# Kernel tuning notes

Measured on AMD Instinct MI355X. Metric: run time of the kernel, lower is better.

## Reference

```python
import math, functools
import numpy as np
import jax
import jax.numpy as jnp
from jax import lax

D_MODEL = 1024
BATCH = 2
SEQ = 8192
DEPTH = 2
DEC_BATCH = 128
DEC_SEQ = 4
PAST_LEN = 2048
PAGE_SIZE = 128

MIX_WIDTH = D_MODEL // 2
N_BRANCH = 3
NSA_HEADS = 8
NSA_HD = MIX_WIDTH // NSA_HEADS
NSA_KV = 2
NSA_GRP = NSA_HEADS // NSA_KV
CMP_LEN = 32
CMP_STRIDE = 16
CMP_HIDDEN = 64
SEL_LEN = 64
SEL_TOPK = 16
WINDOW = 512
Q_BLOCK = 128
FORCE_BONUS = 1000.0
GDN_HEADS = 4
GDN_HD = MIX_WIDTH // GDN_HEADS
CONV_W = 4
GDN_CHUNK = 64
RET_HEADS = 4
RET_HD = MIX_WIDTH // RET_HEADS
RET_CHUNK = 128
ROPE_BASE = 10000.0
D_FF = 4 * D_MODEL
PLE_DIM = 256
EPS = 1e-6
NEG = -1e30
IN_SIZES = (NSA_HEADS * NSA_HD, 6 * NSA_KV * NSA_HD, 3 * NSA_HEADS,
            3 * MIX_WIDTH, GDN_HEADS, GDN_HEADS, MIX_WIDTH,
            3 * MIX_WIDTH, MIX_WIDTH, N_BRANCH * D_MODEL)
IN_COLS = sum(IN_SIZES)


def rmsnorm(x, g):
    xf = x.astype(jnp.float32)
    y = xf * lax.rsqrt(jnp.mean(xf * xf, axis=-1, keepdims=True) + EPS)
    return (y * g.astype(jnp.float32)).astype(x.dtype)


def l2norm(x):
    return x * lax.rsqrt(jnp.sum(x * x, axis=-1, keepdims=True) + EPS)


def masked_softmax(s, mask):
    s = jnp.where(mask, s.astype(jnp.float32), NEG)
    return jax.nn.softmax(s, axis=-1) * jnp.any(mask, axis=-1, keepdims=True)


def to_chunks(x, c):
    b, t = x.shape[:2]
    x = x.reshape(b, t // c, c, *x.shape[2:])
    return jnp.swapaxes(jnp.moveaxis(x, 1, 0), 2, 3)


def from_chunks(x):
    x = jnp.moveaxis(jnp.swapaxes(x, 2, 3), 0, 1)
    return x.reshape(x.shape[0], -1, *x.shape[3:])


def rotary(x, pos):
    half = x.shape[-1] // 2
    inv = ROPE_BASE ** (-jnp.linspace(0.0, 1.0, half, dtype=jnp.float32))
    ang = pos.astype(jnp.float32)[:, None] * inv[None, :]
    cos = jnp.cos(ang)[None, :, None, :]
    sin = jnp.sin(ang)[None, :, None, :]
    xf = x.astype(jnp.float32)
    x1, x2 = xf[..., :half], xf[..., half:]
    return jnp.concatenate([x1 * cos - x2 * sin, x2 * cos + x1 * sin], axis=-1)


def compress(k, pe, w1, w2):
    b, t = k.shape[:2]
    nsub = t // CMP_STRIDE
    sub = k[:, :nsub * CMP_STRIDE].reshape(b, nsub, CMP_STRIDE, NSA_KV, NSA_HD)
    blocks = jnp.concatenate([sub[:, :-1], sub[:, 1:]], axis=2) + pe[:, None, :]
    flat = jnp.swapaxes(blocks, 2, 3).reshape(b, nsub - 1, NSA_KV, CMP_LEN * NSA_HD)
    return jax.nn.gelu(flat @ w1) @ w2


def nsa_core(q, q_pos, kc, vc, ks, vs, kw, vw, kw_pos, g):
    bsz, tq = q.shape[:2]
    scale = NSA_HD ** -0.5
    qg = q.reshape(bsz, tq, NSA_KV, NSA_GRP, NSA_HD)
    nc, ns = kc.shape[1], ks.shape[1]
    c_start = jnp.arange(nc) * CMP_STRIDE
    m_c = (c_start[None, :] + CMP_LEN - 1) <= q_pos[:, None]
    p_c = masked_softmax(jnp.einsum('btgjd,bngd->btgjn', qg, kc) * scale, m_c[None, :, None, None, :])
    o_c = jnp.einsum('btgjn,bngd->btgjd', p_c.astype(vc.dtype), vc)
    blk = jnp.arange(ns)
    overlap = ((c_start[:, None] < (blk[None, :] + 1) * SEL_LEN)
               & (blk[None, :] * SEL_LEN < c_start[:, None] + CMP_LEN)).astype(jnp.float32)
    imp = jnp.einsum('btgn,ns->btgs', jnp.sum(p_c, axis=3), overlap)
    valid = blk[None, :] * SEL_LEN <= q_pos[:, None]
    cur = q_pos[:, None] // SEL_LEN
    forced = (blk[None, :] == 0) | (blk[None, :] == cur) | (blk[None, :] == cur - 1)
    score = jnp.where(valid[None, :, None, :], imp + jnp.where(forced, FORCE_BONUS, 0.0)[None, :, None, :], NEG)
    _, idx = lax.top_k(score, min(SEL_TOPK, ns))
    sel_ok = jnp.take_along_axis(jnp.broadcast_to(valid[None, :, None, :], score.shape), idx, axis=-1)
    bi = jnp.arange(bsz)[:, None, None, None]
    gi = jnp.arange(NSA_KV)[None, None, :, None]
    kb = ks[bi, idx, :, gi, :]
    vb = vs[bi, idx, :, gi, :]
    kpos = idx[..., None] * SEL_LEN + jnp.arange(SEL_LEN)
    m_s = sel_ok[..., None] & (kpos <= q_pos[None, :, None, None, None])
    s_s = jnp.einsum('btgjd,btgkld->btgjkl', qg, kb) * scale
    p_s = masked_softmax(s_s.reshape(bsz, tq, NSA_KV, NSA_GRP, -1), m_s.reshape(bsz, tq, NSA_KV, 1, -1))
    o_s = jnp.einsum('btgjkl,btgkld->btgjd', p_s.reshape(s_s.shape).astype(vb.dtype), vb)
    m_w = ((kw_pos[None, :] <= q_pos[:, None]) & (kw_pos[None, :] > q_pos[:, None] - WINDOW)
           & (kw_pos[None, :] >= 0))
    p_w = masked_softmax(jnp.einsum('btgjd,bwgd->btgjw', qg, kw) * scale, m_w[None, :, None, None, :])
    o_w = jnp.einsum('btgjw,bwgd->btgjd', p_w.astype(vw.dtype), vw)
    gg = g.reshape(bsz, tq, NSA_KV, NSA_GRP, 3)
    o = gg[..., 0:1] * o_c + gg[..., 1:2] * o_s + gg[..., 2:3] * o_w
    return o.reshape(bsz, tq, NSA_HEADS * NSA_HD)


def nsa_prompt(q, kv, kvw, g, cmp_pe, cmp_w1, cmp_w2):
    bsz, t = q.shape[:2]
    kc = compress(kv[:, :, 0], cmp_pe[0], cmp_w1[0], cmp_w2[0])
    vc = compress(kv[:, :, 1], cmp_pe[1], cmp_w1[1], cmp_w2[1])
    ks = kv[:, :, 2].reshape(bsz, t // SEL_LEN, SEL_LEN, NSA_KV, NSA_HD)
    vs = kv[:, :, 3].reshape(bsz, t // SEL_LEN, SEL_LEN, NSA_KV, NSA_HD)
    win_pad = jnp.pad(kvw, ((0, 0), (WINDOW, 0), (0, 0), (0, 0), (0, 0)))
    span = WINDOW + Q_BLOCK

    def one_block(blk):
        s0 = blk * Q_BLOCK
        qb = lax.dynamic_slice_in_dim(q, s0, Q_BLOCK, axis=1)
        gb = lax.dynamic_slice_in_dim(g, s0, Q_BLOCK, axis=1)
        wb = lax.dynamic_slice_in_dim(win_pad, s0, span, axis=1)
        q_pos = s0 + jnp.arange(Q_BLOCK)
        kw_pos = s0 - WINDOW + jnp.arange(span)
        return nsa_core(qb, q_pos, kc, vc, ks, vs, wb[:, :, 0], wb[:, :, 1], kw_pos, gb)

    out = lax.map(one_block, jnp.arange(t // Q_BLOCK))
    out = jnp.moveaxis(out, 0, 1).reshape(bsz, t, NSA_HEADS * NSA_HD)
    return out, kv, kvw[:, t - min(WINDOW, t):]


def nsa_sample(q, kv, kvw, g, cache_kv, page_table, cache_win, cmp_pe, cmp_w1, cmp_w2):
    bsz, t = q.shape[:2]
    past = cache_kv[page_table].reshape(bsz, -1, 4, NSA_KV, NSA_HD).astype(kv.dtype)
    full = jnp.concatenate([past, kv], axis=1)
    tk = full.shape[1]
    kc = compress(full[:, :, 0], cmp_pe[0], cmp_w1[0], cmp_w2[0])
    vc = compress(full[:, :, 1], cmp_pe[1], cmp_w1[1], cmp_w2[1])
    ns = -(-tk // SEL_LEN)
    sel = jnp.pad(full[:, :, 2:4], ((0, 0), (0, ns * SEL_LEN - tk), (0, 0), (0, 0), (0, 0)))
    sel = sel.reshape(bsz, ns, SEL_LEN, 2, NSA_KV, NSA_HD)
    win = jnp.concatenate([cache_win.astype(kvw.dtype), kvw], axis=1)
    wk = cache_win.shape[1]
    kw_pos = PAST_LEN - wk + jnp.arange(wk + t)
    q_pos = PAST_LEN + jnp.arange(t)
    out = nsa_core(q, q_pos, kc, vc, sel[:, :, :, 0], sel[:, :, :, 1], win[:, :, 0], win[:, :, 1], kw_pos, g)
    return out, kv, win[:, win.shape[1] - min(WINDOW, tk):]


def causal_conv(x, prev, w):
    t = x.shape[1]
    xp = jnp.concatenate([prev.astype(x.dtype), x], axis=1)
    y = sum(xp[:, j:j + t] * w[j] for j in range(CONV_W))
    return y, xp[:, t:]


def gated_delta(q, k, v, beta, g, s0):
    c = GDN_CHUNK if q.shape[1] % GDN_CHUNK == 0 else q.shape[1]
    incl = jnp.tril(jnp.ones((c, c), bool))
    strict = jnp.tril(jnp.ones((c, c), bool), -1)
    eye = jnp.eye(c, dtype=jnp.float32)

    def step(s, inp):
        qc, kc, vc, bc, gc = inp
        gcum = jnp.cumsum(gc, axis=-1)
        diff = gcum[..., :, None] - gcum[..., None, :]
        decay = jnp.where(incl, jnp.exp(jnp.where(incl, diff, 0.0)), 0.0)
        a = jnp.where(strict, jnp.einsum('bhik,bhjk->bhij', kc, kc) * decay * bc[..., :, None], 0.0)
        rhs = jnp.concatenate([vc * bc[..., None], kc * (bc * jnp.exp(gcum))[..., None]], axis=-1)
        sol = lax.linalg.triangular_solve(eye + a, rhs, left_side=True, lower=True, unit_diagonal=True)
        u, w = sol[..., :GDN_HD], sol[..., GDN_HD:]
        v_new = u - jnp.einsum('bhik,bhkv->bhiv', w, s)
        qk = jnp.einsum('bhik,bhjk->bhij', qc, kc) * decay
        o = (jnp.einsum('bhik,bhkv->bhiv', qc * jnp.exp(gcum)[..., None], s)
             + jnp.einsum('bhij,bhjv->bhiv', qk, v_new))
        glast = gcum[..., -1:]
        s = s * jnp.exp(glast)[..., None] + jnp.einsum('bhjk,bhjv->bhkv', kc * jnp.exp(glast - gcum)[..., None], v_new)
        return s, o

    s, o = lax.scan(step, s0, tuple(to_chunks(a_, c) for a_ in (q, k, v, beta, g)))
    return from_chunks(o), s


def gdn_branch(qkv, a_in, b_in, z, conv_prev, s0, conv_w, a_log, dt_bias, norm_g):
    bsz, t, _ = qkv.shape
    y, conv_state = causal_conv(qkv, conv_prev, conv_w)
    y = jax.nn.silu(y).astype(jnp.float32)
    q, k, v = jnp.split(y, 3, axis=-1)
    shp = (bsz, t, GDN_HEADS, GDN_HD)
    q = l2norm(q.reshape(shp)) * (GDN_HD ** -0.5)
    k = l2norm(k.reshape(shp))
    v = v.reshape(shp)
    beta = jax.nn.sigmoid(b_in.astype(jnp.float32))
    g = -jnp.exp(a_log.astype(jnp.float32)) * jax.nn.softplus(a_in.astype(jnp.float32) + dt_bias.astype(jnp.float32))
    o, s = gated_delta(q, k, v, beta, g, s0.astype(jnp.float32))
    o = rmsnorm(o, norm_g) * jax.nn.silu(z.astype(jnp.float32).reshape(shp))
    return o.reshape(bsz, t, MIX_WIDTH).astype(qkv.dtype), conv_state, s


def retention(qkv, gate, pos, s0):
# ... rest of the reference not shown
```

## Files before the change

### kernel.hip

```cpp
#include <hip/hip_runtime.h>
#include <cstdio>
#include <cstdint>
namespace pg8 {
#define PG8_LAS __attribute__((address_space(3)))
typedef unsigned short bf16_t;
typedef short bf16x8 __attribute__((ext_vector_type(8)));
typedef float f32x4 __attribute__((ext_vector_type(4)));
typedef unsigned u32x4 __attribute__((ext_vector_type(4)));
constexpr int BM = 256, BK = 64, HALF = 128, HTB = HALF * BK * 2  , STAGE_BYTES = 8 * HTB, NXCD = 8, WGM = 8;

__host__ __device__ __forceinline__ int lds_byte(int r, int c) { const int st = (r >> 4) * 2 + (c >> 5), rr = r & 15, cc = c & 31, ob = rr * 64 + cc * 2; return st * 1024 + (ob ^ (((ob >> 9) & 1) << 5)); }
__host__ __device__ __forceinline__ void stage_rc(int b, int& R, int& C) { const int st = b / 1024, sb = b % 1024, swz = sb ^ (((sb >> 9) & 1) << 5); R = (st >> 1) * 16 + swz / 64; C = (st & 1) * 32 + (swz % 64) / 2; }
__host__ __device__ __forceinline__ int perm32(int rho) { const int n = rho >> 4, i = rho & 15; return 8 * (i >> 2) + 4 * n + (i & 3); }

struct Unit { int pm, pn; };
struct Gemm { const bf16_t* A; const bf16_t* Bt; int M, N, K; int lda, ldb; int a_shift, a_off; };

struct StaticOrder {
    int nM, nN, nwg, G, c;
    __host__ __device__ void init(int M, int N, int G_, int c_) { nM = M / BM; nN = N / BM; nwg = nM * nN; G = G_; c = c_; }
    __host__ __device__ bool next(int i, Unit& u) const {
        const long L = (long)i * G + c; if (L >= nwg) return false;
        int wgid = (int)L; { const int q = nwg / NXCD, r = nwg % NXCD, xcd = wgid % NXCD, off = wgid / NXCD; wgid = (xcd < r ? xcd * (q + 1) : r * (q + 1) + (xcd - r) * q) + off; }
        const int nig = WGM * nN, gid = wgid / nig, fm = gid * WGM, gsz = (nM - fm) < WGM ? (nM - fm) : WGM;
// ... 393 lines not shown
    gu32* ctl;
    int tid, lane, wave, G, bid;
};
DI bf16x8 ld_frag_g(const bf16* p) { return __builtin_bit_cast(bf16x8, *(const v4u*)p); }
DI bf16x8 ld_frag_l(const LAS unsigned char* p) { return *(const LAS bf16x8*)p; }
DI f32x4 mfma16(bf16x8 a, bf16x8 b, f32x4 c) { return __builtin_amdgcn_mfma_f32_16x16x32_bf16(a, b, c, 0, 0, 0); }
DI bf16x8 pack_frag(const f32x4 a, const f32x4 b) { return __builtin_bit_cast(bf16x8, pack8(a, b)); }
DI int lane_id() { int l; asm volatile("v_mbcnt_lo_u32_b32 %0, -1, 0\n\tv_mbcnt_hi_u32_b32 %0, -1, %0" : "=v"(l)); return l; }
DI Frame fresh(const Frame& F0) {
    Frame F = F0; int w = F0.wave, g = F0.G, b = F0.bid; asm volatile("" : "+s"(w), "+s"(g), "+s"(b));
    int l = lane_id(); asm volatile("" : "+v"(l));
    unsigned lb = (unsigned)(uintptr_t)F0.lds; asm volatile("" : "+s"(lb)); F.lds = (LAS unsigned char*)(uintptr_t)lb;
    F.wave = w; F.lane = l; F.tid = w * 64 + l; F.G = g; F.bid = b; return F;
}
#define GRID_BAR() do { XcdBarrier b_; b_.bar = (unsigned*)((gu32*)(KWS() + WS_CTL) + CW_BAR); b_.x = xb_xcc_id(); b_.st = (volatile LAS unsigned*)(F.lds + MISC_OFF) + 8; \
    const Frame Fb_ = fresh(F); xcd_barrier(b_, Fb_.tid == 0); } while (0)
DI int win_colmap(int j) {
    if (j < 1280) return j; if (j < 2816) return j + 24; if (j < 8448) return j + 32; if (j < 8472) return j - 8448 + 1280; if (j < 8480) return j - 8472 + 2840; return -1;
}
DI void tr_item(const float* W, int ldw, int k0, int srccol, bf16* WT, size_t dst_row0, int ldt, int kdst0, int nrep, int krep, LAS float* scr, int lane) {
#pragma unroll 8
    for (int i = 0; i < 32; ++i) { const int kk = 2 * i + (lane >> 5); scr[kk * 33 + (lane & 31)] = (srccol >= 0) ? W[(size_t)(k0 + kk) * ldw + srccol] : 0.f; }
    LDS_WAIT(); asm volatile("" ::: "memory");
    const int c = lane & 7;
#pragma unroll
    for (int j = 0; j < 4; ++j) { const int n = (lane >> 3) + 8 * j; const LAS float* s = scr + (8 * c) * 33 + n;
        v4u o; o.x = pk2(s[0 * 33], s[1 * 33]); o.y = pk2(s[2 * 33], s[3 * 33]); o.z = pk2(s[4 * 33], s[5 * 33]); o.w = pk2(s[6 * 33], s[7 * 33]);
        for (int r = 0; r < nrep; ++r) *(v4u*)(WT + (dst_row0 + n) * (size_t)ldt + kdst0 + r * krep + 8 * c) = o; }
    LDS_WAIT(); asm volatile("" ::: "memory");
}
DI void p0_prologue(Frame& F) {
    LAS float* scr = (LAS float*)(F.lds + F.wave * 16384);
    const int gw = F.bid * NWAVES + F.wave, NGW = F.G * NWAVES, lane = F.lane;
    unsigned char* ws = KWS();
    constexpr int I_A = 16 * 272, I_B = 3 * 8 * 32, I_C = 16 * 32, I_D = 16 * 128, I_E = 64 * 32, I_F = 4 * 32, I_G = 16 * 32, I_H = 2 * 32 * 2, I_I = 2 * 2;
    constexpr int I_L = I_A + I_B + I_C + I_D + I_E + I_F + I_G + I_H + I_I;
    for (int it = gw; it < 2 * I_L; it += NGW) {
        const int l = it / I_L; int r = it % I_L;
        if (r < I_A) { const int kb = r / 272, nb = r % 272; tr_item(KIN(11) + (size_t)l * DM * 8480, 8480, 64 * kb, win_colmap(32 * nb + (lane & 31)), (bf16*)(ws + WS_WIN + l * SZ_WIN), 32 * nb, DM, 64 * kb, 1, 0, scr, lane); continue; } r -= I_A;
        if (r < I_B) { const int b = r / 256, kb = (r % 256) / 32, nb = r % 32; tr_item(KIN(19) + (size_t)(l * 3 + b) * 512 * DM, DM, 64 * kb, 32 * nb + (lane & 31), (bf16*)(ws + WS_WBR + l * SZ_WBR), b * 1024 + 32 * nb, 512, 64 * kb, 1, 0, scr, lane); continue; } r -= I_B;
        if (r < I_C) { const int kb = r / 32, nb = r % 32; tr_item(KIN(20) + (size_t)l * DM * DM, DM, 64 * kb, 32 * nb + (lane & 31), (bf16*)(ws + WS_WO3 + l * SZ_WO3), 32 * nb, 3072, 64 * kb, 3, 1024, scr, lane); continue; } r -= I_C;
        if (r < I_D) { const int kb = r / 128, nb = r % 128; tr_item(KIN(22) + (size_t)l * DM * DFF, DFF, 64 * kb, 32 * nb + (lane & 31), (bf16*)(ws + WS_WUP + l * SZ_WUP), 32 * nb, DM, 64 * kb, 1, 0, scr, lane); continue; } r -= I_D;
        if (r < I_E) { const int kb = r / 32, nb = r % 32; tr_item(KIN(23) + (size_t)l * DFF * DM, DM, 64 * kb, 32 * nb + (lane & 31), (bf16*)(ws + WS_WDN + l * SZ_WDN), 32 * nb, DFF, 64 * kb, 1, 0, scr, lane); continue; } r -= I_E;
        if (r < I_F) { const int kb = r / 32, nb = r % 32; tr_item(KIN(24) + (size_t)l * PLE * DM, DM, 64 * kb, 32 * nb + (lane & 31), (bf16*)(ws + WS_WPL + l * SZ_WPL), 32 * nb, PLE, 64 * kb, 1, 0, scr, lane); continue; } r -= I_F;
        if (r < I_G) { const int kb = r / 32, nb = r % 32; tr_item(KIN(25) + (size_t)l * DM * DM, DM, 64 * kb, 32 * nb + (lane & 31), (bf16*)(ws + WS_WPG + l * SZ_WPG), 32 * nb, DM, 64 * kb, 1, 0, scr, lane); continue; } r -= I_G;
        if (r < I_H) { const int kv = r / 64, kb = (r % 64) / 2, nb = r % 2; tr_item(KIN(13) + (size_t)(l * 2 + kv) * 2048 * 64, 64, 64 * kb, 32 * nb + (lane & 31), (bf16*)(ws + WS_W1T + l * SZ_W1T) + (size_t)kv * 64 * 2048, 32 * nb, 2048, 64 * kb, 1, 0, scr, lane); continue; } r -= I_H;
        { const int kv = r / 2, nb = r % 2; tr_item(KIN(14) + (size_t)(l * 2 + kv) * 64 * 64, 64, 0, 32 * nb + (lane & 31), (bf16*)(ws + WS_W2T + l * SZ_W2T) + (size_t)kv * 64 * 64, 32 * nb, 64, 0, 1, 0, scr, lane); }
    }
    float* XR = (float*)(ws + WS_XR); bf16* XGA = (bf16*)(ws + WS_XGA); float* SSA = (float*)(ws + WS_SSA); bf16* P16 = (bf16*)(ws + WS_P16);
    const float* g0 = KIN(10);
    for (int row = gw; row < MROWS; row += NGW) {
        const float* xs = (row < MP) ? KIN(0) + (size_t)row * DM : KIN(1) + (size_t)(row - MP) * DM;
        float ss = 0.f;
#pragma unroll
        for (int j = 0; j < 2; ++j) {
            const int c = j * 512 + lane * 8;
            f32x4 a = *(const f32x4*)(xs + c), b = *(const f32x4*)(xs + c + 4);
            *(f32x4*)(XR + (size_t)row * DM + c) = a; *(f32x4*)(XR + (size_t)row * DM + c + 4) = b;
            ss += (a[0] * a[0] + a[1] * a[1]) + (a[2] * a[2] + a[3] * a[3]) + (b[0] * b[0] + b[1] * b[1]) + (b[2] * b[2] + b[3] * b[3]);
            const f32x4 ga = *(const f32x4*)(g0 + c), gb = *(const f32x4*)(g0 + c + 4);
            *(v4u*)(XGA + (size_t)row * DM + c) = pack8(a * ga, b * gb);
        }
        ss = wave_sum(ss, lane);
        if (lane < 16) SSA[(size_t)row * 16 + lane] = (lane == 0) ? ss : 0.f;
#pragma unroll
        for (int l = 0; l < 2; ++l) {
            const float* ps = (row < MP) ? KIN(8) + ((size_t)l * MP + row) * PLE : KIN(9) + ((size_t)l * MS + (row - MP)) * PLE;
            const f32x4 a = *(const f32x4*)(ps + lane * 4);
            v2u o; o.x = pk2(a[0], a[1]); o.y = pk2(a[2], a[3]);
            *(v2u*)(P16 + ((size_t)l * MROWS + row) * PLE + lane * 4) = o;
        }
    }
    const int gt = F.bid * NTHREADS + F.tid, NGT = F.G * NTHREADS;
    f32x2* ROT = (f32x2*)(ws + WS_ROT);
    for (int e = gt; e < TP * 64; e += NGT) {
        const int pos = e >> 6, i = e & 63;
        const float x = (float)i * (1.0f / 63.0f);
        const float inv = exp2f(-x * 13.287712379549449f);
        const float ang = (float)pos * inv;
        const double rev = (double)ang * 0.15915494309189535;
        const float fr = (float)(rev - floor(rev));
        ROT[e] = (f32x2){__builtin_amdgcn_cosf(fr), __builtin_amdgcn_sinf(fr)};
    }
    for (int e = gt; e < 2 * 128 * 508 * 64; e += NGT) {
        const int ls = e / (508 * 64), r = e % (508 * 64);
        const f32x4 v = *(const f32x4*)(KIN(3) + (size_t)ls * 512 * 256 + 4 * 256 + (size_t)r * 4);
        *(f32x4*)(KOUT() + O_WINS + (size_t)ls * 512 * 256 + (size_t)r * 4) = v;
    }
}
DI float gelu_tanh(float x) { const float u = 0.7978845608028654f * (x + 0.044715f * x * x * x); const float e = __expf(2.f * u); return 0.5f * x * (1.f + (1.f - 2.f / (e + 1.f))); }
DI bf16x8 mk_frag(v2u a, v2u b) { v4u w; w.x = a.x; w.y = a.y; w.z = b.x; w.w = b.y; return __builtin_bit_cast(bf16x8, w); }

DI void compress_job(Frame& F, int layer, int job) {
    int lane = F.lane, wave = F.wave; asm volatile("" : "+v"(lane), "+s"(wave));
    const int tid = wave * 64 + lane, quad = lane >> 4, rl = lane & 15;
    unsigned char* ws = KWS();
    const bool sample = job < 256;
    int kv, bs, g0, nbase;
    if (sample) { kv = job >> 7; bs = job & 127; g0 = 0; nbase = 0; }
    else { const int j2 = job - 256; kv = j2 >> 3; bs = (j2 >> 2) & 1; g0 = (j2 >> 1) & 1; nbase = (j2 & 1) * 256; }
    const bf16* W1T = (const bf16*)(ws + WS_W1T + layer * SZ_W1T) + (size_t)kv * 64 * 2048;
    const bf16* W2T = (const bf16*)(ws + WS_W2T + layer * SZ_W2T) + (size_t)kv * 64 * 64;
    const float* pe = KIN(12) + (size_t)(layer * 2 + kv) * 32 * 64;
    const bf16* Z = (const bf16*)(ws + WS_Z);
    const int* pt = (const int*)KIN(7);
    const float* cache = KIN(2);
    LAS unsigned char* LW = F.lds;
    int gg[2], nn[2];
#pragma unroll
    for (int tl = 0; tl < 2; ++tl) { const int T = 2 * wave + tl; if (sample) { gg[tl] = T >> 3; nn[tl] = 16 * (T & 7) + rl; } else { gg[tl] = g0; nn[tl] = nbase + 16 * T + rl; } }
    f32x4 h[2][4];
#pragma unroll
    for (int tl = 0; tl < 2; ++tl)
#pragma unroll
        for (int i = 0; i < 4; ++i) h[tl][i] = (f32x4){0.f, 0.f, 0.f, 0.f};
#pragma unroll 1
    for (int c = 0; c < 4; ++c) {
        __syncthreads();
#pragma unroll
        for (int k = 0; k < 8; ++k) { const int pc = tid + 512 * k, r = pc >> 6, c16 = pc & 63;
            *(LAS v4u*)(LW + r * 1040 + c16 * 16) = *(const v4u*)(W1T + (size_t)r * 2048 + c * 512 + c16 * 8); }
        __syncthreads();
#pragma unroll 4
        for (int kk = 0; kk < 16; ++kk) {
            const int j = 8 * c + (kk >> 1), dim0 = (kk & 1) * 32 + quad * 8;
            const f32x4 pe0 = *(const f32x4*)(pe + j * 64 + dim0), pe1 = *(const f32x4*)(pe + j * 64 + dim0 + 4);
            bf16x8 xb[2];
#pragma unroll
            for (int tl = 0; tl < 2; ++tl) {
                f32x4 x0, x1;
                if (!sample) { const size_t row = (size_t)bs * TP + 16 * nn[tl] + j; unpack8(*(const v4u*)(Z + row * LDZ + ZC_KC + kv * 128 + gg[tl] * 64 + dim0), x0, x1); }
                else { int pos = 16 * nn[tl] + j; pos = pos > 2047 ? 2047 : pos; const int phys = pt[bs * 16 + (pos >> 7)];
                    const float* p = cache + ((size_t)(layer * 2560 + phys) * 128 + (pos & 127)) * 512 + kv * 128 + gg[tl] * 64 + dim0; x0 = *(const f32x4*)p; x1 = *(const f32x4*)(p + 4); }
                xb[tl] = pack_frag(x0 + pe0, x1 + pe1);
            }
#pragma unroll
            for (int ht = 0; ht < 4; ++ht) {
                const bf16x8 a = ld_frag_l(LW + (16 * ht + rl) * 1040 + (kk * 32 + quad * 8) * 2);
                h[0][ht] = mfma16(a, xb[0], h[0][ht]); h[1][ht] = mfma16(a, xb[1], h[1][ht]);
            }
        }
    }
#pragma unroll
    for (int tl = 0; tl < 2; ++tl) {
#pragma unroll
        for (int ht = 0; ht < 4; ++ht)
#pragma unroll
            for (int i = 0; i < 4; ++i) h[tl][ht][i] = gelu_tanh(h[tl][ht][i]);
        bf16x8 gb[2]; gb[0] = pack_frag(h[tl][0], h[tl][1]); gb[1] = pack_frag(h[tl][2], h[tl][3]);
        const int n = nn[tl], g = gg[tl];
        bf16* dst = sample ? (bf16*)(ws + WS_KCS) + ((((size_t)kv * 128 + bs) * 128 + n) * 2 + g) * 64 : (bf16*)(ws + WS_KC) + ((((size_t)kv * 2 + bs) * 512 + n) * 2 + g) * 64;
        const bool zero = sample && n == 127;
#pragma unroll
        for (int ot = 0; ot < 4; ++ot) {
            f32x4 o = (f32x4){0.f, 0.f, 0.f, 0.f};
#pragma unroll
            for (int s = 0; s < 2; ++s) {
                const bf16* wp = W2T + (16 * ot + rl) * 64 + 32 * s + 4 * quad;
                o = mfma16(mk_frag(*(const v2u*)wp, *(const v2u*)(wp + 16)), gb[s], o);
            }
            v2u w; w.x = zero ? 0u : pk2(o[0], o[1]); w.y = zero ? 0u : pk2(o[2], o[3]);
            *(v2u*)(dst + 16 * ot + 4 * quad) = w;
        }
    }
    __syncthreads();
}

DI int kperm(int idx) { const int s = idx >> 5, r = idx & 31; return 32 * s + 8 * ((r >> 2) & 3) + 4 * (r >> 4) + (r & 3); }
DI float softplusf_(float x) { return x > 20.f ? x : __logf(1.f + __expf(x)); }
DI float ret_lg(int h) { return h == 0 ? -0.031748697f : h == 1 ? -0.015748357f : h == 2 ? -0.007843178f : -0.0039138994f; }
// ... 923 lines not shown
        *(LAS v4u*)(LS + j * 272 + cc * 16) = *(const v4u*)(RST + (size_t)j * 128 + cc * 8);
        const v4u w = *(const v4u*)(Z + (size_t)(row0 + j) * LDZ + ZC_RQKV + 1024 + h * 128 + cc * 8);
        LAS unsigned char* d = LV + (cc * 8) * 272 + j * 2;
        *(LAS bf16*)(d) = (bf16)(w.x & 0xffff); *(LAS bf16*)(d + 272) = (bf16)(w.x >> 16); *(LAS bf16*)(d + 2 * 272) = (bf16)(w.y & 0xffff); *(LAS bf16*)(d + 3 * 272) = (bf16)(w.y >> 16);
        *(LAS bf16*)(d + 4 * 272) = (bf16)(w.z & 0xffff); *(LAS bf16*)(d + 5 * 272) = (bf16)(w.z >> 16); *(LAS bf16*)(d + 6 * 272) = (bf16)(w.w & 0xffff); *(LAS bf16*)(d + 7 * 272) = (bf16)(w.w >> 16);
    }
    __syncthreads();
    const float lg = ret_lg(h);
    const int il = 16 * wave + rl;
    bf16x8 qb[4];
#pragma unroll
    for (int s = 0; s < 4; ++s) qb[s] = ld_frag_l(LQ + il * 272 + (32 * s + 8 * quad) * 2);
    f32x4 C[8];
    const float qdec = __expf((float)(il + 1) * lg);
#pragma unroll
    for (int dt = 0; dt < 8; ++dt) {
        f32x4 a = (f32x4){0.f, 0.f, 0.f, 0.f};
#pragma unroll
        for (int s = 0; s < 4; ++s) a = mfma16(ld_frag_l(LS + (16 * dt + rl) * 272 + (32 * s + 8 * quad) * 2), qb[s], a);
        C[dt] = a * qdec;
    }
    for (int s2 = 0; s2 <= (wave >> 1); ++s2) {
        f32x4 P[2];
#pragma unroll
        for (int e = 0; e < 2; ++e) {
            const int jt = 2 * s2 + e;
            f32x4 a = (f32x4){0.f, 0.f, 0.f, 0.f};
            if (jt <= wave) {
#pragma unroll
                for (int s = 0; s < 4; ++s) a = mfma16(ld_frag_l(LK + (16 * jt + rl) * 272 + (32 * s + 8 * quad) * 2), qb[s], a);
#pragma unroll
                for (int i = 0; i < 4; ++i) { const int jj = 16 * jt + 4 * quad + i; a[i] = (il >= jj) ? a[i] * __expf((float)(il - jj) * lg) : 0.f; }
            }
            P[e] = a;
        }
        const bf16x8 pb = pack_frag(P[0], P[1]);
#pragma unroll
        for (int dt = 0; dt < 8; ++dt) {
            const LAS unsigned char* vp = LV + (16 * dt + rl) * 272 + (32 * s2 + 4 * quad) * 2;
            C[dt] = mfma16(mk_frag(*(const LAS v2u*)vp, *(const LAS v2u*)(vp + 32)), pb, C[dt]);
        }
    }
    float ss = 0.f;
#pragma unroll
    for (int dt = 0; dt < 8; ++dt) ss += (C[dt][0] * C[dt][0] + C[dt][1] * C[dt][1]) + (C[dt][2] * C[dt][2] + C[dt][3] * C[dt][3]);
    ss += shx<16>(ss, lane); ss += shx<32>(ss, lane);
    const float scl = rsqrtf(ss * (1.f / 128.f) + EPS);
    const size_t row = (size_t)row0 + il;
#pragma unroll
    for (int dt = 0; dt < 8; ++dt) {
        const v2u gwd = *(const v2u*)(Z + row * LDZ + ZC_RG + h * 128 + 16 * dt + 4 * quad);
        v2u w; w.x = pk2(C[dt][0] * scl * siluf_(lo_bf(gwd.x)), C[dt][1] * scl * siluf_(hi_bf(gwd.x))); w.y = pk2(C[dt][2] * scl * siluf_(lo_bf(gwd.y)), C[dt][3] * scl * siluf_(hi_bf(gwd.y)));
        *(v2u*)((bf16*)(ws + WS_MIX) + row * 1536 + 1024 + h * 128 + 16 * dt + 4 * quad) = w;
    }
    __syncthreads();
}
DI void gdn_out_row(Frame& F, int layer, int row) {
    const int lane = F.lane;
    unsigned char* ws = KWS();
    const float* o = (const float*)(ws + WS_OGDN) + (size_t)row * 512 + lane * 8;
    const f32x4 a = *(const f32x4*)o, b = *(const f32x4*)(o + 4);
    float ss = (a[0] * a[0] + a[1] * a[1]) + (a[2] * a[2] + a[3] * a[3]) + (b[0] * b[0] + b[1] * b[1]) + (b[2] * b[2] + b[3] * b[3]);
    ss += shx<1>(ss, lane); ss += shx<2>(ss, lane); ss += shx<4>(ss, lane); ss += shx<8>(ss, lane);
    const float scl = rsqrtf(ss * (1.f / 128.f) + EPS);
    const float* ng = KIN(18) + layer * 128 + (lane & 15) * 8;
    const f32x4 ga = *(const f32x4*)ng, gb = *(const f32x4*)(ng + 4);
    f32x4 za, zb; unpack8(*(const v4u*)((const bf16*)(ws + WS_Z) + (size_t)row * LDZ + ZC_GZ + lane * 8), za, zb);
    f32x4 ra, rb;
#pragma unroll
    for (int e = 0; e < 4; ++e) { ra[e] = a[e] * scl * ga[e] * siluf_(za[e]); rb[e] = b[e] * scl * gb[e] * siluf_(zb[e]); }
    *(v4u*)((bf16*)(ws + WS_MIX) + (size_t)row * 1536 + 512 + lane * 8) = pack8(ra, rb);
}
DI void final_row(Frame& F, int row) {
    const int lane = F.lane;
    const float* x = (const float*)(KWS() + WS_XR) + (size_t)row * DM;
    float* y = (row < MP) ? KOUT() + O_YP + (size_t)row * DM : KOUT() + O_YS + (size_t)(row - MP) * DM;
    f32x4 v[4]; float ss = 0.f;
#pragma unroll
    for (int j = 0; j < 4; ++j) { v[j] = *(const f32x4*)(x + 256 * j + lane * 4); ss += (v[j][0] * v[j][0] + v[j][1] * v[j][1]) + (v[j][2] * v[j][2] + v[j][3] * v[j][3]); }
    const float scl = rsqrtf(wave_sum(ss, lane) * (1.f / DM) + EPS);
#pragma unroll
    for (int j = 0; j < 4; ++j) *(f32x4*)(y + 256 * j + lane * 4) = v[j] * scl * *(const f32x4*)(KIN(26) + 256 * j + lane * 4);
}
#ifndef PH_P0
#define PH_P0 1
#endif
#ifndef PH_A
#define PH_A 1
#endif
#ifndef PH_B0a
#define PH_B0a 1
#endif
#ifndef PH_B0b
#define PH_B0b 1
#endif
#ifndef PH_B0c
#define PH_B0c 1
#endif
#ifndef PH_B0d
#define PH_B0d 1
#endif
#ifndef PH_SCAN
#define PH_SCAN 1
#endif
#ifndef PH_RSCAN
#define PH_RSCAN 1
#endif
#ifndef PH_NSAP
#define PH_NSAP 1
#endif
#ifndef PH_NSAS
#define PH_NSAS 1
#endif
#ifndef PH_B2
#define PH_B2 1
#endif
#ifndef PH_C
#define PH_C 1
#endif
#ifndef PH_XBAR
#define PH_XBAR 0
#endif
#ifndef PH_D
#define PH_D 1
#endif
#ifndef PH_E
#define PH_E 1
#endif
#ifndef PH_F
#define PH_F 1
#endif
#ifndef PH_G1
#define PH_G1 1
#endif
#ifndef PH_G2
#define PH_G2 1
#endif
struct Args { const void* in[27]; float* out; unsigned char* ws; };
__global__ void __launch_bounds__(NTHREADS, 2) mk_fwd(Args args) {
    extern __shared__ __attribute__((aligned(16))) unsigned char lds_raw[];
    Frame F;
    F.lds = (LAS unsigned char*)lds_raw;
    F.wave = __builtin_amdgcn_readfirstlane((int)threadIdx.x >> 6); F.lane = 0; F.tid = 0;
    F.G = gridDim.x; F.bid = blockIdx.x;
    F.ctl = (gu32*)(KWS() + WS_CTL);
    { const Frame Fp = fresh(F); for (int u = Fp.tid; u < (LDS_BYTES - LDSCTL_OFF) / 4; u += NTHREADS) ((LAS unsigned*)(F.lds + LDSCTL_OFF))[u] = 0u;
      __syncthreads();
      (void)xcd_barrier_post((unsigned*)(F.ctl + CW_BAR), (volatile LAS unsigned*)(F.lds + MISC_OFF) + 8, Fp.tid == 0); }
    const int G = F.G, bid = F.bid;

        for (int rp_ = 0; rp_ < PH_P0; ++rp_) {
    { Frame Fp = fresh(F); p0_prologue(Fp); }
        }
    GRID_BAR();

    for (int layer = 0; layer < NLAYER; ++layer) {
        for (int rp_ = 0; rp_ < PH_A; ++rp_) {
        {
            const Frame Fg = fresh(F); const int G = Fg.G, bid = Fg.bid;
            unsigned char* ws = KWS();
            pg8::Gemm g{(const bf16*)(ws + WS_XGA), (const bf16*)(ws + WS_WIN + layer * SZ_WIN), MROWS, LDZ, DM, DM, DM, 31, 0};
            pg8::StaticOrder S; S.init(MROWS, LDZ, G, bid);
            epi::EpiA E{(bf16*)(ws + WS_Z), (float*)(ws + WS_ZS), (const float*)(ws + WS_SSA), KOUT(), layer};
            pg8::gemm_phase<epi::EpiA, pg8::StaticOrder, true, true>(Fg.lds, g, S, E, Fg.tid);
        }
        }
        GRID_BAR();
        for (int rp_ = 0; rp_ < PH_B0a; ++rp_) {
        { Frame Fp = fresh(F); for (int u = Fp.bid; u < 1024; u += Fp.G) gdn_prep_unit(Fp, layer, u); }
        }
        for (int rp_ = 0; rp_ < PH_B0b; ++rp_) {
        { Frame Fp = fresh(F); for (int u = Fp.bid; u < 512; u += Fp.G) ret_prep_unit(Fp, layer, u); }
        }
        for (int rp_ = 0; rp_ < PH_B0c; ++rp_) {
        { Frame Fp = fresh(F); for (int u = Fp.bid; u < 1024; u += Fp.G) sample_rec_unit(Fp, layer, u); }
        }
        for (int rp_ = 0; rp_ < PH_B0d; ++rp_) {
        { Frame Fp = fresh(F); for (int t = Fp.bid; t < 256 + 16; t += Fp.G) compress_job(Fp, layer, t); }
        }
        GRID_BAR();
        {
            Frame Fp = fresh(F);
            gu32* qbase = F.ctl + CW_QUEUE + 512 * layer;
            volatile LAS int* qslot = (volatile LAS int*)(F.lds + MISC_OFF) + 16;
            constexpr int NQ = 8 * PH_SCAN, NS = 128 * PH_NSAS, NR = 32 * PH_RSCAN, NP = 256 * PH_NSAP;
            const int pref = (int)(xb_xcc_id() & 3u);
            for (;;) {
                if (Fp.tid == 0) {
                    int kind = -1, idx = 0;
                    const int a = (int)__hip_atomic_fetch_add(qbase, 1u, __ATOMIC_RELAXED, __HIP_MEMORY_SCOPE_AGENT);
                    if (a < NQ + NS + NR) { kind = 4; idx = a; }
                    else {
                        for (int k = 0; k < 4 && kind < 0; ++k) { const int s = (pref + k) & 3;
                            if ((int)__hip_atomic_load(qbase + 64 * (1 + s), __ATOMIC_RELAXED, __HIP_MEMORY_SCOPE_AGENT) < NP) {
                                const int r = (int)__hip_atomic_fetch_add(qbase + 64 * (1 + s), 1u, __ATOMIC_RELAXED, __HIP_MEMORY_SCOPE_AGENT);
                                if (r < NP) { kind = s; idx = r; } } }
                    }
                    qslot[0] = kind; qslot[1] = idx;
                }
                __syncthreads();
                int kind = qslot[0], it = qslot[1];
                __syncthreads();
                kind = __builtin_amdgcn_readfirstlane(kind); it = __builtin_amdgcn_readfirstlane(it);
                if (kind < 0) break;
                if (kind < 4) nsa_prompt_unit(Fp, layer, (kind << 8) | (255 - (it & 255)));
                else if (it < NQ) gdn_scan_chain(Fp, layer, it & 7);
                else if (it < NQ + NS) nsa_sample_unit(Fp, layer, (it - NQ) & 127);
                else ret_scan_part(Fp, layer, (it - NQ - NS) & 31);
            }
        }
        GRID_BAR();
        for (int rp_ = 0; rp_ < PH_B2; ++rp_) {
        { Frame Fp = fresh(F); for (int u = Fp.bid; u < 512; u += Fp.G) ret_out_unit(Fp, layer, u); }
        { Frame Fp = fresh(F); for (int r = Fp.bid * NWAVES + Fp.wave; r < MROWS; r += Fp.G * NWAVES) gdn_out_row(Fp, layer, r); }
        }
        GRID_BAR();
        for (int rp_ = 0; rp_ < PH_C; ++rp_) {
        {
            const Frame Fg = fresh(F); const int G = Fg.G, bid = Fg.bid;
            unsigned char* ws = KWS();
            pg8::Gemm g{(const bf16*)(ws + WS_MIX), (const bf16*)(ws + WS_WBR + layer * SZ_WBR), MROWS, 3072, 512, 1536, 512, 2, 1024};
            pg8::StaticOrder S; S.init(MROWS, 3072, G, bid);
            epi::EpiC E{(const bf16*)(ws + WS_Z), (bf16*)(ws + WS_GATED)};
            pg8::gemm_phase<epi::EpiC, pg8::StaticOrder, true, true>(Fg.lds, g, S, E, Fg.tid);
        }
        }
        GRID_BAR();
        for (int rp_ = 0; rp_ < PH_D; ++rp_) {
        {
            const Frame Fg = fresh(F); const int G = Fg.G, bid = Fg.bid;
            unsigned char* ws = KWS();
            pg8::Gemm g{(const bf16*)(ws + WS_GATED), (const bf16*)(ws + WS_WO3 + layer * SZ_WO3), MROWS, DM, 3072, 3072, 3072, 31, 0};
            pg8::StaticOrder S; S.init(MROWS, DM, G, bid);
            epi::EpiRes E{(float*)(ws + WS_XR), (bf16*)(ws + WS_XGB), KIN(21) + layer * DM, (float*)(ws + WS_SSB), nullptr, (rp_ + 1 < PH_D) ? 3 : 0};
            pg8::gemm_phase<epi::EpiRes, pg8::StaticOrder, true, true>(Fg.lds, g, S, E, Fg.tid);
        }
        }
        GRID_BAR();
        for (int rp_ = 0; rp_ < PH_E; ++rp_) {
        {
            const Frame Fg = fresh(F); const int G = Fg.G, bid = Fg.bid;
            unsigned char* ws = KWS();
            pg8::Gemm g{(const bf16*)(ws + WS_XGB), (const bf16*)(ws + WS_WUP + layer * SZ_WUP), MROWS, DFF, DM, DM, DM, 31, 0};
            pg8::StaticOrder S; S.init(MROWS, DFF, G, bid);
            epi::EpiUp E{(bf16*)(ws + WS_HMID), (const float*)(ws + WS_SSB)};
            pg8::gemm_phase<epi::EpiUp, pg8::StaticOrder, true, true>(Fg.lds, g, S, E, Fg.tid);
        }
        }
        GRID_BAR();
        for (int rp_ = 0; rp_ < PH_F; ++rp_) {
        {
            const Frame Fg = fresh(F); const int G = Fg.G, bid = Fg.bid;
            unsigned char* ws = KWS();
            pg8::Gemm g{(const bf16*)(ws + WS_HMID), (const bf16*)(ws + WS_WDN + layer * SZ_WDN), MROWS, DM, DFF, DFF, DFF, 31, 0};
            pg8::StaticOrder S; S.init(MROWS, DM, G, bid);
            epi::EpiRes E{(float*)(ws + WS_XR), (bf16*)(ws + WS_XGC), nullptr, nullptr, nullptr, (rp_ + 1 < PH_F) ? 3 : 0};
            pg8::gemm_phase<epi::EpiRes, pg8::StaticOrder, true, true>(Fg.lds, g, S, E, Fg.tid);
        }
        }
        GRID_BAR();
        for (int rp_ = 0; rp_ < PH_G1; ++rp_) {
        {
            const Frame Fg = fresh(F); const int G = Fg.G, bid = Fg.bid;
            unsigned char* ws = KWS();
            int kple = PLE; asm volatile("" : "+s"(kple));
            pg8::Gemm g{(const bf16*)(ws + WS_P16) + (size_t)layer * MROWS * PLE, (const bf16*)(ws + WS_WPL + layer * SZ_WPL), MROWS, DM, kple, PLE, PLE, 31, 0};
            pg8::StaticOrder S; S.init(MROWS, DM, G, bid);
            epi::EpiRes E{nullptr, nullptr, nullptr, nullptr, (float*)(ws + WS_TPLE), 1};
            pg8::gemm_phase<epi::EpiRes, pg8::StaticOrder, true, true>(Fg.lds, g, S, E, Fg.tid);
        }
        }
        for (int rp_ = 0; rp_ < PH_G2; ++rp_) {
        {
            const Frame Fg = fresh(F); const int G = Fg.G, bid = Fg.bid;
            unsigned char* ws = KWS();
            const bool more = layer + 1 < NLAYER;
            pg8::Gemm g{(const bf16*)(ws + WS_XGC), (const bf16*)(ws + WS_WPG + layer * SZ_WPG), MROWS, DM, DM, DM, DM, 31, 0};
            pg8::StaticOrder S; S.init(MROWS, DM, G, bid);
            epi::EpiRes E{(float*)(ws + WS_XR), more ? (bf16*)(ws + WS_XGA) : nullptr, more ? KIN(10) + (layer + 1) * DM : nullptr, more ? (float*)(ws + WS_SSA) : nullptr, (float*)(ws + WS_TPLE), (rp_ + 1 < PH_G2) ? 3 : 2};
            pg8::gemm_phase<epi::EpiRes, pg8::StaticOrder, true, true>(Fg.lds, g, S, E, Fg.tid);
        }
        }
        GRID_BAR();
    }
    for (int xb_ = 0; xb_ < PH_XBAR; ++xb_) GRID_BAR();
    { Frame Fp = fresh(F); for (int r = Fp.bid * NWAVES + Fp.wave; r < MROWS; r += Fp.G * NWAVES) final_row(Fp, r); }
}

extern "C" void kernel_launch(void* const* d_in, const int* in_sizes, int n_in, void* d_out, int out_size, void* d_ws, size_t ws_size, hipStream_t stream) {
    static int grid = 0;
    if (grid == 0) {
        if (n_in != 27 || ws_size < WS_END) { fprintf(stderr, "kernel_launch: unexpected shapes (n_in %d out %d ws %zu, need %zu)\n", n_in, out_size, ws_size, (size_t)WS_END); grid = -1; return; }
        int dev = 0, cus = 0;
        if (hipGetDevice(&dev) != hipSuccess || hipDeviceGetAttribute(&cus, hipDeviceAttributeMultiprocessorCount, dev) != hipSuccess) { grid = -1; return; }
        if (hipFuncSetAttribute((const void*)mk_fwd, hipFuncAttributeMaxDynamicSharedMemorySize, LDS_BYTES) != hipSuccess) { fprintf(stderr, "kernel_launch: hipFuncSetAttribute failed\n"); grid = -1; return; }
        int per_cu = 0;
        if (hipOccupancyMaxActiveBlocksPerMultiprocessor(&per_cu, (const void*)mk_fwd, NTHREADS, LDS_BYTES) != hipSuccess || per_cu < 1) fprintf(stderr, "kernel_launch: occupancy query reports %d\n", per_cu);
        (void)hipGetLastError();
        grid = cus;
    }
    if (grid < 0) return;
    if (hipMemsetAsync((char*)d_ws + WS_CTL, 0, CTL_ZERO_BYTES, stream) != hipSuccess) return;
    Args a{};
    for (int i = 0; i < 27; ++i) a.in[i] = d_in[i];
    a.out = (float*)d_out; a.ws = (unsigned char*)d_ws;
    hipLaunchKernelGGL(mk_fwd, dim3(grid), dim3(NTHREADS), LDS_BYTES, stream, a);
}
```

Measured before the change: 4.582 ms.

## Split trunk GEMMs: big-tile path for prompt rows, split-K small-tile path for sample rows

The dense GEMM phases (branch merge, output projection, up/down MLP, PLE and PLE gate) now run the 256-row tiled pipeline only over the prompt rows. The 512 sample rows (16 blocks of 32 rows) go through a new split-K kernel: 8 waves each take a slice of K with direct-from-global MFMA loads, then reduce through LDS and apply matching epilogues. The aim is to stop padding the small decode group into large 256x256 tiles and to give more work units to the grid. The window-cache copy loop is also unrolled by 8 so more loads are in flight. The cost is a second epilogue implementation that must stay consistent with the first, plus extra barriers and global-memory operand traffic.

```diff
diff --git a/kernel.hip b/kernel.hip
--- a/kernel.hip
+++ b/kernel.hip
@@ -499,10 +499,17 @@
         const float fr = (float)(rev - floor(rev));
         ROT[e] = (f32x2){__builtin_amdgcn_cosf(fr), __builtin_amdgcn_sinf(fr)};
     }
-    for (int e = gt; e < 2 * 128 * 508 * 64; e += NGT) {
-        const int ls = e / (508 * 64), r = e % (508 * 64);
-        const f32x4 v = *(const f32x4*)(KIN(3) + (size_t)ls * 512 * 256 + 4 * 256 + (size_t)r * 4);
-        *(f32x4*)(KOUT() + O_WINS + (size_t)ls * 512 * 256 + (size_t)r * 4) = v;
+    {
+        const float* src = KIN(3); float* dst = KOUT() + O_WINS;
+        constexpr int NE = 2 * 128 * 508 * 64;
+        for (int e0 = gt; e0 < NE; e0 += 8 * NGT) {
+            f32x4 v[8];
+#pragma unroll
+            for (int u = 0; u < 8; ++u) { const int e = e0 + u * NGT; const int ec = e < NE ? e : NE - 1; const int ls = ec / (508 * 64), r = ec % (508 * 64);
+                v[u] = *(const f32x4*)(src + (size_t)ls * 512 * 256 + 4 * 256 + (size_t)r * 4); }
+#pragma unroll
+            for (int u = 0; u < 8; ++u) { const int e = e0 + u * NGT; if (e < NE) { const int ls = e / (508 * 64), r = e % (508 * 64); *(f32x4*)(dst + (size_t)ls * 512 * 256 + (size_t)r * 4) = v[u]; } }
+        }
     }
 }
 DI float gelu_tanh(float x) { const float u = 0.7978845608028654f * (x + 0.044715f * x * x * x); const float e = __expf(2.f * u); return 0.5f * x * (1.f + (1.f - 2.f / (e + 1.f))); }
@@ -1592,6 +1599,82 @@
 #pragma unroll
     for (int j = 0; j < 4; ++j) *(f32x4*)(y + 256 * j + lane * 4) = v[j] * scl * *(const f32x4*)(KIN(26) + 256 * j + lane * 4);
 }
+template <class Epi>
+DI void sgemm_tile(Frame& F, const bf16* A, int lda, const bf16* Bt, int ldb, int K, int row0, int col0, const Epi& E) {
+    int lane = F.lane, wave = F.wave; asm volatile("" : "+v"(lane), "+s"(wave));
+    const int tid = wave * 64 + lane, quad = lane >> 4, rl = lane & 15;
+    const int kper = K >> 3, nks = kper >> 5;
+    f32x4 acc[2][4];
+#pragma unroll
+    for (int rt = 0; rt < 2; ++rt)
+#pragma unroll
+        for (int ct = 0; ct < 4; ++ct) acc[rt][ct] = (f32x4){0.f, 0.f, 0.f, 0.f};
+    const bf16* ap = A + (size_t)(row0 + rl) * lda + wave * kper + quad * 8;
+    const bf16* bp = Bt + (size_t)(col0 + rl) * ldb + wave * kper + quad * 8;
+#pragma unroll 4
+    for (int ks = 0; ks < nks; ++ks) {
+        bf16x8 a[2], b[4];
+#pragma unroll
+        for (int rt = 0; rt < 2; ++rt) a[rt] = ld_frag_g(ap + (size_t)(16 * rt) * lda + ks * 32);
+#pragma unroll
+        for (int ct = 0; ct < 4; ++ct) b[ct] = ld_frag_g(bp + (size_t)(16 * ct) * ldb + ks * 32);
+#pragma unroll
+        for (int rt = 0; rt < 2; ++rt)
+#pragma unroll
+            for (int ct = 0; ct < 4; ++ct) acc[rt][ct] = mfma16(a[rt], b[ct], acc[rt][ct]);
+    }
+    LAS float* RED = (LAS float*)F.lds;
+#pragma unroll
+    for (int rt = 0; rt < 2; ++rt)
+#pragma unroll
+        for (int ct = 0; ct < 4; ++ct)
+#pragma unroll
+            for (int i = 0; i < 4; ++i) RED[wave * 2176 + (16 * rt + 4 * quad + i) * 68 + 16 * ct + rl] = acc[rt][ct][i];
+    __syncthreads();
+    const int r = tid >> 4, c4 = (tid & 15) * 4;
+    f32x4 v = *(const LAS f32x4*)(RED + r * 68 + c4);
+#pragma unroll
+    for (int w = 1; w < 8; ++w) v += *(const LAS f32x4*)(RED + w * 2176 + r * 68 + c4);
+    E(row0 + r, col0 + c4, v, lane);
+    __syncthreads();
+}
+DI v2u pack4(const f32x4 v) { v2u w; w.x = pk2(v[0], v[1]); w.y = pk2(v[2], v[3]); return w; }
+struct SEpiC {
+    const bf16* Z; bf16* G;
+    DI void operator()(int row, int col, f32x4 v, int lane) const {
+        const v2u gw = *(const v2u*)(Z + (size_t)row * LDZ + ZC_MG + col);
+        v[0] *= sigmoidf_(lo_bf(gw.x)); v[1] *= sigmoidf_(hi_bf(gw.x)); v[2] *= sigmoidf_(lo_bf(gw.y)); v[3] *= sigmoidf_(hi_bf(gw.y));
+        *(v2u*)(G + (size_t)row * 3072 + col) = pack4(v);
+    }
+};
+struct SEpiRes {
+    float* XR; bf16* XG; const float* gvec; float* SS; float* T; int mode;
+    DI void operator()(int row, int col, f32x4 v, int lane) const {
+        const size_t o = (size_t)row * DM + col;
+        if (mode == 1) { *(f32x4*)(T + o) = v; return; }
+        f32x4 x = *(const f32x4*)(XR + o);
+        if (mode == 2) { const f32x4 t = *(const f32x4*)(T + o);
+#pragma unroll
+            for (int e = 0; e < 4; ++e) v[e] = t[e] * sigmoidf_(v[e]); }
+        x += v;
+        *(f32x4*)(XR + o) = x;
+        if (XG) { f32x4 y = x; if (gvec) y *= *(const f32x4*)(gvec + col); *(v2u*)(XG + o) = pack4(y); }
+        if (SS) { float ssq = (x[0] * x[0] + x[1] * x[1]) + (x[2] * x[2] + x[3] * x[3]);
+            ssq += shx<1>(ssq, lane); ssq += shx<2>(ssq, lane); ssq += shx<4>(ssq, lane); ssq += shx<8>(ssq, lane);
+            if ((lane & 15) == 0) SS[(size_t)row * 16 + (col >> 6)] = ssq; }
+    }
+};
+struct SEpiUp {
+    bf16* H; const float* SS;
+    DI void operator()(int row, int col, f32x4 v, int lane) const {
+        const f32x4 p0 = *(const f32x4*)(SS + (size_t)row * 16), p1 = *(const f32x4*)(SS + (size_t)row * 16 + 4), p2 = *(const f32x4*)(SS + (size_t)row * 16 + 8), p3 = *(const f32x4*)(SS + (size_t)row * 16 + 12);
+        const f32x4 ps = (p0 + p1) + (p2 + p3);
+        const float rstd = rsqrtf(((ps[0] + ps[1]) + (ps[2] + ps[3])) * (1.f / DM) + EPS);
+#pragma unroll
+        for (int e = 0; e < 4; ++e) { const float a = fmaxf(v[e] * rstd, 0.f); v[e] = a * a; }
+        *(v2u*)(H + (size_t)row * DFF + col) = pack4(v);
+    }
+};
 #ifndef PH_P0
 #define PH_P0 1
 #endif
@@ -1729,10 +1812,15 @@
         {
             const Frame Fg = fresh(F); const int G = Fg.G, bid = Fg.bid;
             unsigned char* ws = KWS();
-            pg8::Gemm g{(const bf16*)(ws + WS_MIX), (const bf16*)(ws + WS_WBR + layer * SZ_WBR), MROWS, 3072, 512, 1536, 512, 2, 1024};
-            pg8::StaticOrder S; S.init(MROWS, 3072, G, bid);
+            pg8::Gemm g{(const bf16*)(ws + WS_MIX), (const bf16*)(ws + WS_WBR + layer * SZ_WBR), MP, 3072, 512, 1536, 512, 2, 1024};
+            pg8::StaticOrder S; S.init(MP, 3072, G, bid);
             epi::EpiC E{(const bf16*)(ws + WS_Z), (bf16*)(ws + WS_GATED)};
             pg8::gemm_phase<epi::EpiC, pg8::StaticOrder, true, true>(Fg.lds, g, S, E, Fg.tid);
+            {
+                Frame Fs = fresh(F); const SEpiC Es{(const bf16*)(ws + WS_Z), (bf16*)(ws + WS_GATED)};
+                for (int tl = Fs.bid; tl < 16 * 48; tl += Fs.G) { const int rt = tl & 15, ct = tl >> 4, b = ct >> 4;
+                    sgemm_tile(Fs, (const bf16*)(ws + WS_MIX) + b * 512, 1536, (const bf16*)(ws + WS_WBR + layer * SZ_WBR), 512, 512, MP + 32 * rt, 64 * ct, Es); }
+            }
         }
         }
         GRID_BAR();
@@ -1740,10 +1828,14 @@
         {
             const Frame Fg = fresh(F); const int G = Fg.G, bid = Fg.bid;
             unsigned char* ws = KWS();
-            pg8::Gemm g{(const bf16*)(ws + WS_GATED), (const bf16*)(ws + WS_WO3 + layer * SZ_WO3), MROWS, DM, 3072, 3072, 3072, 31, 0};
-            pg8::StaticOrder S; S.init(MROWS, DM, G, bid);
+            pg8::Gemm g{(const bf16*)(ws + WS_GATED), (const bf16*)(ws + WS_WO3 + layer * SZ_WO3), MP, DM, 3072, 3072, 3072, 31, 0};
+            pg8::StaticOrder S; S.init(MP, DM, G, bid);
             epi::EpiRes E{(float*)(ws + WS_XR), (bf16*)(ws + WS_XGB), KIN(21) + layer * DM, (float*)(ws + WS_SSB), nullptr, (rp_ + 1 < PH_D) ? 3 : 0};
             pg8::gemm_phase<epi::EpiRes, pg8::StaticOrder, true, true>(Fg.lds, g, S, E, Fg.tid);
+            if (rp_ + 1 == PH_D) {
+                Frame Fs = fresh(F); const SEpiRes Es{(float*)(ws + WS_XR), (bf16*)(ws + WS_XGB), KIN(21) + layer * DM, (float*)(ws + WS_SSB), nullptr, 0};
+                for (int tl = Fs.bid; tl < 256; tl += Fs.G) sgemm_tile(Fs, (const bf16*)(ws + WS_GATED), 3072, (const bf16*)(ws + WS_WO3 + layer * SZ_WO3), 3072, 3072, MP + 32 * (tl & 15), 64 * (tl >> 4), Es);
+            }
         }
         }
         GRID_BAR();
@@ -1751,10 +1843,14 @@
         {
             const Frame Fg = fresh(F); const int G = Fg.G, bid = Fg.bid;
             unsigned char* ws = KWS();
-            pg8::Gemm g{(const bf16*)(ws + WS_XGB), (const bf16*)(ws + WS_WUP + layer * SZ_WUP), MROWS, DFF, DM, DM, DM, 31, 0};
-            pg8::StaticOrder S; S.init(MROWS, DFF, G, bid);
+            pg8::Gemm g{(const bf16*)(ws + WS_XGB), (const bf16*)(ws + WS_WUP + layer * SZ_WUP), MP, DFF, DM, DM, DM, 31, 0};
+            pg8::StaticOrder S; S.init(MP, DFF, G, bid);
             epi::EpiUp E{(bf16*)(ws + WS_HMID), (const float*)(ws + WS_SSB)};
             pg8::gemm_phase<epi::EpiUp, pg8::StaticOrder, true, true>(Fg.lds, g, S, E, Fg.tid);
+            {
+                Frame Fs = fresh(F); const SEpiUp Es{(bf16*)(ws + WS_HMID), (const float*)(ws + WS_SSB)};
+                for (int tl = Fs.bid; tl < 16 * 64; tl += Fs.G) sgemm_tile(Fs, (const bf16*)(ws + WS_XGB), DM, (const bf16*)(ws + WS_WUP + layer * SZ_WUP), DM, DM, MP + 32 * (tl & 15), 64 * (tl >> 4), Es);
+            }
         }
         }
         GRID_BAR();
@@ -1762,10 +1858,14 @@
         {
             const Frame Fg = fresh(F); const int G = Fg.G, bid = Fg.bid;
             unsigned char* ws = KWS();
-            pg8::Gemm g{(const bf16*)(ws + WS_HMID), (const bf16*)(ws + WS_WDN + layer * SZ_WDN), MROWS, DM, DFF, DFF, DFF, 31, 0};
-            pg8::StaticOrder S; S.init(MROWS, DM, G, bid);
+            pg8::Gemm g{(const bf16*)(ws + WS_HMID), (const bf16*)(ws + WS_WDN + layer * SZ_WDN), MP, DM, DFF, DFF, DFF, 31, 0};
+            pg8::StaticOrder S; S.init(MP, DM, G, bid);
             epi::EpiRes E{(float*)(ws + WS_XR), (bf16*)(ws + WS_XGC), nullptr, nullptr, nullptr, (rp_ + 1 < PH_F) ? 3 : 0};
             pg8::gemm_phase<epi::EpiRes, pg8::StaticOrder, true, true>(Fg.lds, g, S, E, Fg.tid);
+            if (rp_ + 1 == PH_F) {
+                Frame Fs = fresh(F); const SEpiRes Es{(float*)(ws + WS_XR), (bf16*)(ws + WS_XGC), nullptr, nullptr, nullptr, 0};
+                for (int tl = Fs.bid; tl < 256; tl += Fs.G) sgemm_tile(Fs, (const bf16*)(ws + WS_HMID), DFF, (const bf16*)(ws + WS_WDN + layer * SZ_WDN), DFF, DFF, MP + 32 * (tl & 15), 64 * (tl >> 4), Es);
+            }
         }
         }
         GRID_BAR();
@@ -1774,10 +1874,14 @@
             const Frame Fg = fresh(F); const int G = Fg.G, bid = Fg.bid;
             unsigned char* ws = KWS();
             int kple = PLE; asm volatile("" : "+s"(kple));
-            pg8::Gemm g{(const bf16*)(ws + WS_P16) + (size_t)layer * MROWS * PLE, (const bf16*)(ws + WS_WPL + layer * SZ_WPL), MROWS, DM, kple, PLE, PLE, 31, 0};
-            pg8::StaticOrder S; S.init(MROWS, DM, G, bid);
+            pg8::Gemm g{(const bf16*)(ws + WS_P16) + (size_t)layer * MROWS * PLE, (const bf16*)(ws + WS_WPL + layer * SZ_WPL), MP, DM, kple, PLE, PLE, 31, 0};
+            pg8::StaticOrder S; S.init(MP, DM, G, bid);
             epi::EpiRes E{nullptr, nullptr, nullptr, nullptr, (float*)(ws + WS_TPLE), 1};
             pg8::gemm_phase<epi::EpiRes, pg8::StaticOrder, true, true>(Fg.lds, g, S, E, Fg.tid);
+            {
+                Frame Fs = fresh(F); const SEpiRes Es{nullptr, nullptr, nullptr, nullptr, (float*)(ws + WS_TPLE), 1};
+                for (int tl = Fs.bid; tl < 256; tl += Fs.G) sgemm_tile(Fs, (const bf16*)(ws + WS_P16) + (size_t)layer * MROWS * PLE, PLE, (const bf16*)(ws + WS_WPL + layer * SZ_WPL), PLE, PLE, MP + 32 * (tl & 15), 64 * (tl >> 4), Es);
+            }
         }
         }
         for (int rp_ = 0; rp_ < PH_G2; ++rp_) {
@@ -1785,10 +1889,14 @@
             const Frame Fg = fresh(F); const int G = Fg.G, bid = Fg.bid;
             unsigned char* ws = KWS();
             const bool more = layer + 1 < NLAYER;
-            pg8::Gemm g{(const bf16*)(ws + WS_XGC), (const bf16*)(ws + WS_WPG + layer * SZ_WPG), MROWS, DM, DM, DM, DM, 31, 0};
-            pg8::StaticOrder S; S.init(MROWS, DM, G, bid);
+            pg8::Gemm g{(const bf16*)(ws + WS_XGC), (const bf16*)(ws + WS_WPG + layer * SZ_WPG), MP, DM, DM, DM, DM, 31, 0};
+            pg8::StaticOrder S; S.init(MP, DM, G, bid);
             epi::EpiRes E{(float*)(ws + WS_XR), more ? (bf16*)(ws + WS_XGA) : nullptr, more ? KIN(10) + (layer + 1) * DM : nullptr, more ? (float*)(ws + WS_SSA) : nullptr, (float*)(ws + WS_TPLE), (rp_ + 1 < PH_G2) ? 3 : 2};
             pg8::gemm_phase<epi::EpiRes, pg8::StaticOrder, true, true>(Fg.lds, g, S, E, Fg.tid);
+            if (rp_ + 1 == PH_G2) {
+                Frame Fs = fresh(F); const SEpiRes Es{(float*)(ws + WS_XR), more ? (bf16*)(ws + WS_XGA) : nullptr, more ? KIN(10) + (layer + 1) * DM : nullptr, more ? (float*)(ws + WS_SSA) : nullptr, (float*)(ws + WS_TPLE), 2};
+                for (int tl = Fs.bid; tl < 256; tl += Fs.G) sgemm_tile(Fs, (const bf16*)(ws + WS_XGC), DM, (const bf16*)(ws + WS_WPG + layer * SZ_WPG), DM, DM, MP + 32 * (tl & 15), 64 * (tl >> 4), Es);
+            }
         }
         }
         GRID_BAR();
```

Measured after the change: 4.368 ms. 4.7% less time.
